# Performance work log

Measured on AMD Instinct MI355X. Metric: run time of the kernel, lower is better.

## Reference

```python
"""Hybrid bidirectional encoder layer (Hymba-style parallel head groups) applied to two request batches with shared weights.

Inputs: x_prompt (BATCH, SEQ, D_MODEL), x_sample (DEC_BATCH, DEC_SEQ, D_MODEL), per-layer weights with a leading DEPTH axis, final norm gain.
Outputs: (y_prompt (BATCH, SEQ, D_MODEL), y_sample (DEC_BATCH, DEC_SEQ, D_MODEL)).

Layer: h = x + W_out[ rms(A(xn)) * gA ; rms(B(xn)) * gB ],  xn = rmsnorm(x)
       A = LongNet mixture of dilated sliding windows (128,1),(512,4),(2048,16), centred, combined by softmax denominators
       B = banded windowed GQA (+-128) with per-head sink logit
       both with ALiBi -m_h*|t-s|
       y = h + PEER(rmsnorm(h));  final rmsnorm.
"""
import math
import jax, jax.numpy as jnp
from jax import lax

D_MODEL = 2048
BATCH = 4
SEQ = 4096
DEPTH = 1
DEC_BATCH = 1
DEC_SEQ = 8192

HEAD_DIM = 64
N_HEADS_A = 16
N_HEADS_B = 16
N_KV_B = 4
WIDTH_A = N_HEADS_A * HEAD_DIM
WIDTH_B = N_HEADS_B * HEAD_DIM
MIX_WIDTH = WIDTH_A + WIDTH_B
KV_WIDTH_B = N_KV_B * HEAD_DIM
IN_WIDTH = 3 * WIDTH_A + WIDTH_B + 2 * KV_WIDTH_B
DILATED_PATTERNS = ((128, 1), (512, 4), (2048, 16))
LOCAL_WINDOW = 128
PEER_HEADS = 8
PEER_NKEYS = 128
PEER_DKEY = 256
PEER_TOPK = 16
N_EXPERTS = PEER_NKEYS * PEER_NKEYS
TOKEN_CHUNK = 128
RMS_EPS = 1e-6
NEG = -1e30


def rmsnorm(x, g):
    xf = x.astype(jnp.float32)
    y = xf * lax.rsqrt(jnp.mean(xf * xf, axis=-1, keepdims=True) + RMS_EPS)
    return (y * g.astype(jnp.float32)).astype(x.dtype)


def alibi_slopes():
    n = N_HEADS_A + N_HEADS_B
    s = 2.0 ** (-8.0 * jnp.arange(1, n + 1, dtype=jnp.float32) / n)
    return s[0::2], s[1::2]


def banded_attn(q, k, v, slopes, half, step, sink=None):
    """Centred banded attention |t-s| <= half (in sequence units), blocks of `half` queries.
    q: [B,L,Hq,dh], k,v: [B,L,Hk,dh]; distance for ALiBi scaled by `step`.
    Returns out [B,L,Hq,dh] and log-denominator [B,L,Hq]."""
    B, L, Hq, dh = q.shape
    Hk = k.shape[2]
    G = Hq // Hk
    W = half
    nb = -(-L // W)
    Lp = nb * W
    pad = Lp - L
    q = jnp.pad(q, ((0, 0), (0, pad), (0, 0), (0, 0)))
    kp = jnp.pad(k, ((0, 0), (W, pad + W), (0, 0), (0, 0))).reshape(B, nb + 2, W, Hk, dh)
    vp = jnp.pad(v, ((0, 0), (W, pad + W), (0, 0), (0, 0))).reshape(B, nb + 2, W, Hk, dh)
    kwin = jnp.concatenate([kp[:, :-2], kp[:, 1:-1], kp[:, 2:]], axis=2)
    vwin = jnp.concatenate([vp[:, :-2], vp[:, 1:-1], vp[:, 2:]], axis=2)
    qb = q.reshape(B, nb, W, Hk, G, dh)
    s = jnp.einsum('bnqkgd,bnskd->bnkgqs', qb, kwin).astype(jnp.float32) / math.sqrt(dh)
    rel = jnp.arange(3 * W)[None, :] - W - jnp.arange(W)[:, None]
    kpos = jnp.arange(nb)[:, None] * W + jnp.arange(3 * W)[None, :] - W
    valid = (jnp.abs(rel) <= W)[None] & ((kpos >= 0) & (kpos < L))[:, None, :]
    dist = (jnp.abs(rel) * step).astype(jnp.float32)
    bias = -slopes.astype(jnp.float32).reshape(Hk, G)[:, :, None, None] * dist
    s = jnp.where(valid[None, :, None, None], s + bias[None, None], NEG)
    m = jnp.max(s, axis=-1)
    if sink is not None:
        sk = sink.astype(jnp.float32).reshape(Hk, G)[:, :, None]
        m = jnp.maximum(m, sk)
    e = jnp.exp(s - m[..., None])
    den = jnp.sum(e, axis=-1)
    if sink is not None:
        den = den + jnp.exp(sk - m)
    lse = m + jnp.log(den)
    p = e / den[..., None]
    o = jnp.einsum('bnkgqs,bnskd->bnqkgd', p.astype(vwin.dtype), vwin)
    o = o.reshape(B, Lp, Hq, dh)[:, :L]
    lse = lse.transpose(0, 1, 4, 2, 3).reshape(B, Lp, Hq)[:, :L]
    return o, lse


def dilated_attention(q, k, v, slopes):
    """LongNet mixture of centred dilated windows; keys gathered by stride via residue classes.
    q,k,v: [B,S,H,dh] -> [B,S,H,dh]"""
    B, S, H, dh = q.shape
    outs, lses = [], []
    for window, d in DILATED_PATTERNS:
        half = (window // 2) // d
        def split(t):
            return t.reshape(B, S // d, d, H, dh).transpose(0, 2, 1, 3, 4).reshape(B * d, S // d, H, dh)
        o, lse = banded_attn(split(q), split(k), split(v), slopes, half, d)
        outs.append(o.reshape(B, d, S // d, H, dh).transpose(0, 2, 1, 3, 4).reshape(B, S, H, dh).astype(jnp.float32))
        lses.append(lse.reshape(B, d, S // d, H).transpose(0, 2, 1, 3).reshape(B, S, H))
    w = jax.nn.softmax(jnp.stack(lses), axis=0)
    out = jnp.einsum('pbsh,pbshd->bshd', w, jnp.stack(outs))
    return out.astype(q.dtype)


def peer(h, w_pq, sub_keys, expert_u, expert_v):
    """Product-key single-neuron expert retrieval. h: [B,S,D] -> [B,S,D]"""
    B, S, D = h.shape
    T = B * S
    hc = h.reshape(T // TOKEN_CHUNK, TOKEN_CHUNK, D)
    K = PEER_TOPK

    def chunk(xc):
        C = xc.shape[0]
        q = (xc @ w_pq).reshape(C, PEER_HEADS, 2, PEER_DKEY // 2)
        sc = jnp.einsum('chpd,hpnd->chpn', q, sub_keys).astype(jnp.float32)
        v1, i1 = lax.top_k(sc[:, :, 0], K)
        v2, i2 = lax.top_k(sc[:, :, 1], K)
        cand = (v1[..., :, None] + v2[..., None, :]).reshape(C, PEER_HEADS, K * K)
        cid = (i1[..., :, None] * PEER_NKEYS + i2[..., None, :]).reshape(C, PEER_HEADS, K * K)
        top, pos = lax.top_k(cand, K)
        eid = jnp.take_along_axis(cid, pos, axis=-1)
        g = jax.nn.softmax(top, axis=-1)
        ue = expert_u[eid]
        act = jax.nn.gelu(jnp.einsum('cd,chkd->chk', xc, ue).astype(jnp.float32), approximate=False)
        ve = expert_v[eid]
        return jnp.einsum('chk,chkd->cd', (g * act).astype(xc.dtype), ve)

    return lax.map(chunk, hc).reshape(B, S, D)


def trunk(x, norm1_g, w_in, a_out_g, b_out_g, sink, w_out, norm2_g, w_pq, sub_keys, expert_u, expert_v, normf_g):
    B, S, _ = x.shape
    slopes_a, slopes_b = alibi_slopes()
    cuts = [WIDTH_A, 2 * WIDTH_A, 3 * WIDTH_A, 3 * WIDTH_A + WIDTH_B, 3 * WIDTH_A + WIDTH_B + KV_WIDTH_B]
    for l in range(DEPTH):
        xn = rmsnorm(x, norm1_g[l])
        proj = xn @ w_in[l]
        qa, ka, va, qb, kb, vb = jnp.split(proj, cuts, axis=-1)
        qa = qa.reshape(B, S, N_HEADS_A, HEAD_DIM)
        ka = ka.reshape(B, S, N_HEADS_A, HEAD_DIM)
        va = va.reshape(B, S, N_HEADS_A, HEAD_DIM)
        qb = qb.reshape(B, S, N_HEADS_B, HEAD_DIM)
        kb = kb.reshape(B, S, N_KV_B, HEAD_DIM)
        vb = vb.reshape(B, S, N_KV_B, HEAD_DIM)
        oa = dilated_attention(qa, ka, va, slopes_a).reshape(B, S, WIDTH_A)
        ob, _ = banded_attn(qb, kb, vb, slopes_b, LOCAL_WINDOW, 1, sink[l])
        ob = ob.reshape(B, S, WIDTH_B)
        mixed = jnp.concatenate([rmsnorm(oa, a_out_g[l]), rmsnorm(ob, b_out_g[l])], axis=-1)
        x = x + mixed @ w_out[l]
        x = x + peer(rmsnorm(x, norm2_g[l]), w_pq[l], sub_keys[l], expert_u[l], expert_v[l])
    return rmsnorm(x, normf_g)


def setup_inputs(seed: int = 0) -> dict:
    key = jax.random.key(seed)
    ks = jax.random.split(key, 16)
    f32 = jnp.float32
    D = D_MODEL
    nrm = lambda k, shape, sc: jax.random.normal(k, shape, f32) * sc
    return {
        "x_prompt": nrm(ks[0], (BATCH, SEQ, D), 1.0),
        "x_sample": nrm(ks[1], (DEC_BATCH, DEC_SEQ, D), 1.0),
        "norm1_g": 1.0 + nrm(ks[2], (DEPTH, D), 0.02),
        "w_in": nrm(ks[3], (DEPTH, D, IN_WIDTH), D ** -0.5),
        "a_out_g": 1.0 + nrm(ks[4], (DEPTH, WIDTH_A), 0.02),
        "b_out_g": 1.0 + nrm(ks[5], (DEPTH, WIDTH_B), 0.02),
        "sink": nrm(ks[6], (DEPTH, N_HEADS_B), 0.1),
        "w_out": nrm(ks[7], (DEPTH, MIX_WIDTH, D), MIX_WIDTH ** -0.5),
        "norm2_g": 1.0 + nrm(ks[8], (DEPTH, D), 0.02),
        "w_pq": nrm(ks[9], (DEPTH, D, PEER_HEADS * PEER_DKEY), D ** -0.5),
        "sub_keys": nrm(ks[10], (DEPTH, PEER_HEADS, 2, PEER_NKEYS, PEER_DKEY // 2), (PEER_DKEY // 2) ** -0.5),
        "expert_u": nrm(ks[11], (DEPTH, N_EXPERTS, D), D ** -0.5),
        "expert_v": nrm(ks[12], (DEPTH, N_EXPERTS, D), 0.1),
        "normf_g": 1.0 + nrm(ks[13], (D,), 0.02),
    }


def reference(x_prompt, x_sample, norm1_g, w_in, a_out_g, b_out_g, sink, w_out, norm2_g, w_pq, sub_keys, expert_u, expert_v, normf_g):
    y_prompt = trunk(x_prompt, norm1_g, w_in, a_out_g, b_out_g, sink, w_out, norm2_g, w_pq, sub_keys, expert_u, expert_v, normf_g)
    y_sample = trunk(x_sample, norm1_g, w_in, a_out_g, b_out_g, sink, w_out, norm2_g, w_pq, sub_keys, expert_u, expert_v, normf_g)
    return (y_prompt, y_sample)
```

## Files before the change

kernel.hip:

```cpp
#include <hip/hip_runtime.h>
#include <hip/hip_cooperative_groups.h>
#include <cstdio>
#include <cstdint>
namespace cg = cooperative_groups;

#ifndef PROBE_REP
#define PROBE_REP -1
#endif
#ifndef P4_I8
#define P4_I8 0
#endif
#ifndef P1_I8
#define P1_I8 1
#endif
#ifndef P5_I8
#define P5_I8 2
#endif
#ifndef P7A_INV
#define P7A_INV 1
#endif
#ifndef P7A_X2Q
#define P7A_X2Q 1
#endif
#ifndef MK_N_LAUNCHES
#define MK_N_LAUNCHES 1
#endif

__device__ __forceinline__ int fresh_lane() { int l; asm volatile("v_mbcnt_lo_u32_b32 %0, -1, 0\n\tv_mbcnt_hi_u32_b32 %0, -1, %0" : "=v"(l)); return l; }
namespace pg8 {
#define PG8_LAS __attribute__((address_space(3)))
typedef unsigned short bf16_t;
typedef short bf16x8 __attribute__((ext_vector_type(8)));
typedef float f32x4 __attribute__((ext_vector_type(4)));
typedef unsigned u32x4 __attribute__((ext_vector_type(4)));
typedef unsigned u32x2 __attribute__((ext_vector_type(2)));
typedef int i32x4 __attribute__((ext_vector_type(4)));
template <bool I8> struct AccT { typedef f32x4 type; };
template <> struct AccT<true> { typedef i32x4 type; };
template <bool I8> __device__ __forceinline__ typename AccT<I8>::type mma16(bf16x8 b, bf16x8 a, typename AccT<I8>::type c) {
    if constexpr (I8) return __builtin_amdgcn_mfma_i32_16x16x64_i8(__builtin_bit_cast(i32x4, b), __builtin_bit_cast(i32x4, a), c, 0, 0, 0);
    else return __builtin_amdgcn_mfma_f32_16x16x32_bf16(b, a, c, 0, 0, 0);
}
constexpr int BM = 256, BK = 64, HALF = 128, HTB = HALF * BK * 2, STAGE_BYTES = 8 * HTB, NXCD = 8, WGM = 8;

__host__ __device__ __forceinline__ int lds_byte(int r, int c) { const int st = (r >> 4) * 2 + (c >> 5), rr = r & 15, cc = c & 31, ob = rr * 64 + cc * 2; return st * 1024 + (ob ^ (((ob >> 9) & 1) << 5)); }
__host__ __device__ __forceinline__ void stage_rc(int b, int& R, int& C) { const int st = b / 1024, sb = b % 1024, swz = sb ^ (((sb >> 9) & 1) << 5); R = (st >> 1) * 16 + swz / 64; C = (st & 1) * 32 + (swz % 64) / 2; }
__host__ __device__ __forceinline__ int perm32(int rho) { const int n = rho >> 4, i = rho & 15; return 8 * (i >> 2) + 4 * n + (i & 3); }

struct Unit { int pm, pn; };
struct Gemm { const bf16_t* A; const bf16_t* Bt; int M, N, K; };

struct StaticOrder {
    int nM, nN, nwg, G, c;
    __host__ __device__ void init(int M, int N, int G_, int c_) { nM = M / BM; nN = N / BM; nwg = nM * nN; G = G_; c = c_; }
// ... 10 lines not shown
struct OneUnit { Unit u;
    __device__ __forceinline__ bool next(int i, Unit& o) const { if (i != 0) return false; o = u; return true; }
    __device__ __forceinline__ void a_ready(const Unit&) const {}
    __device__ __forceinline__ void done(const Unit&) const {}
};

__device__ __forceinline__ unsigned cvt_pk_bf16(float lo, float hi) { unsigned r; asm volatile("v_cvt_pk_bf16_f32 %0, %1, %2" : "=v"(r) : "v"(lo), "v"(hi)); return r; }

struct EpiBf16 {
    static constexpr bool PERM = true, AFTER_DRAIN = false, I8 = false;
    bf16_t* O; int ldc; const float* ss;
    float qscale;
    __device__ __forceinline__ void operator()(const f32x4 (&acc)[2][2][4][2], const Unit& u, int wr, int wc, int fr, int fq) const {
        const int row0 = u.pm * BM + wr * 64 + fr; const int col0 = u.pn * BM + wc * 32 + 8 * fq;
#pragma unroll
        for (int ai = 0; ai < 2; ++ai)
#pragma unroll
            for (int m = 0; m < 4; ++m) {
                const int r = row0 + ai * HALF + m * 16;
                float sc = (qscale != 0.f && (u.pn < 4 || (u.pn >= 12 && u.pn < 16))) ? qscale : 1.f;
                if (ss) { const f32x4* p = (const f32x4*)(ss + (size_t)r * 32); float s = 0.f;
#pragma unroll
                    for (int i = 0; i < 8; ++i) { const f32x4 v = p[i]; s += (v[0] + v[1]) + (v[2] + v[3]); }
                    sc *= 1.0f / sqrtf(s * (1.0f / 2048.0f) + 1e-6f); }
                bf16_t* rowp = O + (size_t)r * ldc + col0;
#pragma unroll
                for (int bj = 0; bj < 2; ++bj) { const f32x4 v0 = acc[ai][bj][m][0] * sc, v1 = acc[ai][bj][m][1] * sc;
                    u32x4 w; w.x = cvt_pk_bf16(v0[0], v0[1]); w.y = cvt_pk_bf16(v0[2], v0[3]); w.z = cvt_pk_bf16(v1[0], v1[1]); w.w = cvt_pk_bf16(v1[2], v1[3]);
                    *(u32x4*)(rowp + bj * HALF) = w; } }
    }
};
struct EpiBf16I8 {
    static constexpr bool PERM = true, AFTER_DRAIN = false, I8 = true;
    bf16_t* O; int ldc; const float* sa; const float* sw; float qscale;
    __device__ __forceinline__ void operator()(const i32x4 (&acc)[2][2][4][2], const Unit& u, int wr, int wc, int fr, int fq) const {
        const int row0 = u.pm * BM + wr * 64 + fr; const int col0 = u.pn * BM + wc * 32 + 8 * fq;
        f32x4 w0[2], w1[2]; float sav[8];
#pragma unroll
        for (int bj = 0; bj < 2; ++bj) { w0[bj] = *(const f32x4*)(sw + col0 + bj * HALF); w1[bj] = *(const f32x4*)(sw + col0 + bj * HALF + 4); }
#pragma unroll
        for (int i = 0; i < 8; ++i) sav[i] = sa[row0 + (i >> 2) * HALF + (i & 3) * 16];
#pragma unroll
        for (int ai = 0; ai < 2; ++ai)
#pragma unroll
            for (int m = 0; m < 4; ++m) {
                const int r = row0 + ai * HALF + m * 16;
                float sc = sav[4 * ai + m]; if (qscale != 0.f && (u.pn < 4 || (u.pn >= 12 && u.pn < 16))) sc *= qscale;
                bf16_t* rowp = O + (size_t)r * ldc + col0;
#pragma unroll
                for (int bj = 0; bj < 2; ++bj) { const i32x4 a0 = acc[ai][bj][m][0], a1 = acc[ai][bj][m][1];
                    const f32x4 v0 = (f32x4){(float)a0[0], (float)a0[1], (float)a0[2], (float)a0[3]} * w0[bj] * sc, v1 = (f32x4){(float)a1[0], (float)a1[1], (float)a1[2], (float)a1[3]} * w1[bj] * sc;
                    u32x4 w; w.x = cvt_pk_bf16(v0[0], v0[1]); w.y = cvt_pk_bf16(v0[2], v0[3]); w.z = cvt_pk_bf16(v1[0], v1[1]); w.w = cvt_pk_bf16(v1[2], v1[3]);
                    *(u32x4*)(rowp + bj * HALF) = w; } }
    }
};
struct EpiResid {
    static constexpr bool PERM = true, AFTER_DRAIN = false, I8 = false, XQ = (P5_I8 == 2);
    const float* xp; const float* xs; float* out; bf16_t* xb; float* ss; unsigned char* xq; const float* sx;
    __device__ __forceinline__ void operator()(const f32x4 (&acc)[2][2][4][2], const Unit& u, int wr, int wc, int fr, int fq) const {
        const int row0 = u.pm * BM + wr * 64 + fr; const int col0 = u.pn * BM + wc * 32 + 8 * fq;
        f32x4 xv[3][4];
#define EPR_ROW(it) (row0 + ((it) >> 2) * HALF + ((it) & 3) * 16)
#define EPR_LOAD(buf, it) do { const int r_ = EPR_ROW(it); const float* xrow_ = (r_ < 16384) ? (xp + (size_t)r_ * 2048) : (xs + (size_t)(r_ - 16384) * 2048); \
            _Pragma("unroll") for (int q_ = 0; q_ < 4; ++q_) xv[buf][q_] = *(const f32x4*)(xrow_ + col0 + (q_ >> 1) * HALF + (q_ & 1) * 4); } while (0)
        float sxv[8];
#pragma unroll
        for (int i = 0; i < 8; ++i) sxv[i] = XQ ? sx[EPR_ROW(i)] : 1.0f;
        EPR_LOAD(0, 0); EPR_LOAD(1, 1);
#pragma unroll
        for (int it = 0; it < 8; ++it) {
            const int ai = it >> 2, m = it & 3, r = EPR_ROW(it);
            if (it + 2 < 8) EPR_LOAD((it + 2) % 3, it + 2);
            float s = 0.f; const float qi = XQ ? 1.0f / sxv[it] : 0.f;
#pragma unroll
            for (int bj = 0; bj < 2; ++bj) { const int c = col0 + bj * HALF;
                const f32x4 v0 = acc[ai][bj][m][0] + xv[it % 3][bj * 2], v1 = acc[ai][bj][m][1] + xv[it % 3][bj * 2 + 1];
                u32x4 w; w.x = cvt_pk_bf16(v0[0], v0[1]); w.y = cvt_pk_bf16(v0[2], v0[3]); w.z = cvt_pk_bf16(v1[0], v1[1]); w.w = cvt_pk_bf16(v1[2], v1[3]);
                *(u32x4*)(xb + (size_t)r * 2048 + c) = w;
                if (XQ) { u32x2 p; p.x = 0; p.y = 0;
#pragma unroll
                    for (int e = 0; e < 4; ++e) { p.x |= ((unsigned)(int)__builtin_rintf(fminf(fmaxf(v0[e] * qi, -127.0f), 127.0f)) & 0xffu) << (8 * e); p.y |= ((unsigned)(int)__builtin_rintf(fminf(fmaxf(v1[e] * qi, -127.0f), 127.0f)) & 0xffu) << (8 * e); }
                    *(u32x2*)(xq + (size_t)r * 2048 + c) = p; }
                s += ((v0[0] * v0[0] + v0[1] * v0[1]) + (v0[2] * v0[2] + v0[3] * v0[3])) + ((v1[0] * v1[0] + v1[1] * v1[1]) + (v1[2] * v1[2] + v1[3] * v1[3])); }
            s += __shfl_xor(s, 16); s += __shfl_xor(s, 32);
            if (fq == 0) ss[(size_t)r * 32 + u.pn * 4 + wc] = s;
            asm volatile("" ::: "memory"); }
// ... 216 lines not shown
typedef float f32x2 __attribute__((ext_vector_type(2)));

typedef __bf16 bf16x2_t __attribute__((ext_vector_type(2)));
__device__ __forceinline__ unsigned pk2(float lo, float hi) { const f32x2 v = {lo, hi}; return __builtin_bit_cast(unsigned, __builtin_convertvector(v, bf16x2_t)); }
__device__ __forceinline__ float bflo(unsigned w) { return __builtin_bit_cast(float, w << 16); }
__device__ __forceinline__ float bfhi(unsigned w) { return __builtin_bit_cast(float, w & 0xffff0000u); }
__device__ __forceinline__ float wave_sum(float v) {
#pragma unroll
    for (int o = 1; o < 64; o <<= 1) v += __shfl_xor(v, o);
    return v;
}

struct Args { const float* in[14]; float* out; unsigned char* ws; int ph_lo, ph_hi; };

struct Frame {
    LAS unsigned char* lds; unsigned char* lds_g;
    int tid, lane, wave, vcu, G;
    const float *xp, *xs, *norm1_g, *w_in, *a_out_g, *b_out_g, *sink, *w_out, *norm2_g, *w_pq, *sub_keys, *expert_u, *expert_v, *normf_g;
    float* out; unsigned char* ws;
};


#define XB_TMO      128
#define XB_XCNT(j)  (256  + 64 * (j))
#define XB_XSUB(j)  (1280 + 64 * (j))
#define XB_XGEN(j)  (2304 + 64 * (j))
#define XB_TOP      3328
#define XB_TOPGEN   3392
#define XCD_BAR_WORDS 3456
#define XB_SPIN_CAP (1u << 22)
__device__ __forceinline__ unsigned xb_ld(unsigned* p)              { return __hip_atomic_load(p, __ATOMIC_RELAXED, __HIP_MEMORY_SCOPE_AGENT); }
__device__ __forceinline__ unsigned xb_add(unsigned* p, unsigned v) { return __hip_atomic_fetch_add(p, v, __ATOMIC_RELAXED, __HIP_MEMORY_SCOPE_AGENT); }
__device__ __forceinline__ unsigned xb_xcc_id() { return (unsigned)__builtin_amdgcn_s_getreg((3 << 11) | 20) & 0xFu; }
#define XB_SPIN(cond, bar) do { unsigned _sp = 0; while (cond) { __builtin_amdgcn_s_sleep(1); \
    if ((++_sp & 255u) == 0u) { if (xb_ld(&(bar)[XB_TMO])) break; if (_sp > XB_SPIN_CAP) { atomicAdd(&(bar)[XB_TMO], 1u); break; } } } } while (0)
struct XcdBarrier { unsigned* bar; unsigned x; volatile LAS unsigned* st; };
__device__ __forceinline__ XcdBarrier xcd_barrier_post(unsigned* bar, volatile LAS unsigned* st) {
    XcdBarrier b; b.bar = bar; b.x = xb_xcc_id(); b.st = st;
    if (threadIdx.x == 0) st[2] = xb_add(&bar[XB_XCNT(b.x)], 1u);
    return b;
}
__device__ __forceinline__ void xcd_barrier_complete(unsigned* bar, unsigned x, unsigned& nloc, unsigned& nx) {
    const unsigned G = gridDim.x * gridDim.y * gridDim.z;
    unsigned sum, cnt, mine, sp = 0u;
    for (;;) {
        sum = 0u; cnt = 0u; mine = 0u;
#pragma unroll
        for (unsigned j = 0; j < 16; ++j) { const unsigned c = xb_ld(&bar[XB_XCNT(j)]); sum += c; cnt += (c > 0u) ? 1u : 0u; mine = (j == x) ? c : mine; }
        if (sum == G) break;
        __builtin_amdgcn_s_sleep(1);
        if ((++sp & 255u) == 0u) { if (xb_ld(&bar[XB_TMO])) break; if (sp > XB_SPIN_CAP) { atomicAdd(&bar[XB_TMO], 1u); break; } }
    }
    nloc = mine > 0u ? mine : 1u; nx = cnt > 0u ? cnt : 1u;
}
__device__ __forceinline__ void xcd_barrier(const XcdBarrier& b) {
    asm volatile("s_waitcnt vmcnt(0)" ::: "memory");
    __syncthreads();
    if (threadIdx.x == 0) {
        unsigned* bar = b.bar;
        __builtin_amdgcn_s_waitcnt(0);
        unsigned nloc = b.st[0], nx = b.st[1];
        if (nloc == 0u) { xcd_barrier_complete(bar, b.x, nloc, nx); b.st[0] = nloc; b.st[1] = nx; }
        const unsigned old = xb_add(&bar[XB_XSUB(b.x)], 1u);
        const unsigned gen = old / nloc;
        if (old + 1u == (gen + 1u) * nloc) {
            __builtin_amdgcn_fence(__ATOMIC_RELEASE, "agent");
            asm volatile("s_waitcnt vmcnt(0)" ::: "memory");
// ... 61 lines not shown
#define P0_CMAX_ITEM(W, KS, CM, HASKS) P0_CMAX_ITEM_N(W, KS, CM, DM, HASKS)
#define P0_CMAX_ITEM_N(W, KS, CM, NN, HASKS) do { const int nblk_ = (NN) / 32, kb_ = r / nblk_, nb_ = r % nblk_; float mx_ = 0.f; \
            _Pragma("unroll 32") for (int i_ = 0; i_ < 32; ++i_) { const int k_ = 64 * kb_ + 2 * i_ + (lane >> 5); float v_ = (W)[(size_t)k_ * (NN) + 32 * nb_ + (lane & 31)]; if (HASKS) v_ *= ((const float*)(KS))[k_]; mx_ = fmaxf(mx_, fabsf(v_)); } \
            mx_ = fmaxf(mx_, __shfl_xor(mx_, 32)); \
            if (lane < 32) atomicMax((unsigned*)(F.ws + (CM)) + 32 * nb_ + lane, __builtin_bit_cast(unsigned, mx_)); } while (0)
#if P1_I8
        if (r < I_IN) { P0_CMAX_ITEM_N(F.w_in, (const float*)nullptr, WS_CMAX_IN, INW, 0); continue; } r -= I_IN;
#else
        if (r < I_IN) { p0_transpose_item<false>(F.w_in, DM, INW, WinT, nullptr, scr, r, lane); continue; } r -= I_IN;
#endif
#if P4_I8
        if (r < I_OUT) { P0_CMAX_ITEM(F.w_out, (const float*)nullptr, WS_CMAX, 0); continue; } r -= I_OUT;
#else
        if (r < I_OUT) { p0_transpose_item<false>(F.w_out, DM, DM, (bf16*)(F.ws + WS_WOUT), nullptr, scr, r, lane); continue; } r -= I_OUT;
#endif
#if P5_I8
        P0_CMAX_ITEM(F.w_pq, F.norm2_g, WS_CMAX2, 1); continue;
#endif
#if !P5_I8
        p0_transpose_item<true>(F.w_pq, DM, DM, WpqT, F.norm2_g, scr, r, lane);
#endif
    }
    { bf16* SK = (bf16*)(F.ws + WS_SK);
      for (int i = gw * 64 + lane; i < 65536; i += NGW * 64) { const f32x4 v = ((const f32x4*)F.sub_keys)[i]; v2u o; o.x = pk2(v[0], v[1]); o.y = pk2(v[2], v[3]); ((v2u*)SK)[i] = o; } }
    { unsigned char* U = F.ws + WS_U; unsigned char* V = F.ws + WS_V; float* US = (float*)(F.ws + WS_US); float* VS = (float*)(F.ws + WS_VS);
      float g2[32];
#pragma unroll
      for (int j = 0; j < 2; ++j)
#pragma unroll
          for (int q = 0; q < 4; ++q) { const f32x4 t = *(const f32x4*)(F.norm2_g + 1024 * j + 16 * lane + 4 * q); g2[16 * j + 4 * q] = t[0]; g2[16 * j + 4 * q + 1] = t[1]; g2[16 * j + 4 * q + 2] = t[2]; g2[16 * j + 4 * q + 3] = t[3]; }
#define P0_ROWSRC(row) (((row) < 16384 ? F.expert_u + (size_t)(row) * DM : F.expert_v + (size_t)((row) - 16384) * DM) + 16 * lane)
      f32x4 cur[8], nxt[8];
#define P0_ROWOF(n) ((((n) >> 4) * NGW + gw) * 16 + ((n) & 15))
      if (gw < 2048) { const float* s0 = P0_ROWSRC(P0_ROWOF(0));
#pragma unroll
          for (int q = 0; q < 8; ++q) cur[q] = *(const f32x4*)(s0 + 1024 * (q >> 2) + 4 * (q & 3)); }
#pragma unroll 1
      for (int n = 0; P0_ROWOF(n) < 32768; ++n) {
          const int row = P0_ROWOF(n);
          const bool isu = row < 16384; const int e = isu ? row : row - 16384;
          unsigned char* dst = (isu ? U : V) + (size_t)e * 128;
          { const int rn = (P0_ROWOF(n + 1) < 32768) ? P0_ROWOF(n + 1) : row; const float* sn = P0_ROWSRC(rn);
#pragma unroll
            for (int q = 0; q < 8; ++q) nxt[q] = *(const f32x4*)(sn + 1024 * (q >> 2) + 4 * (q & 3)); }
          float v[32]; float am = 0.f;
#pragma unroll
          for (int q = 0; q < 8; ++q)
#pragma unroll
              for (int c = 0; c < 4; ++c) { float x = cur[q][c]; if (isu) x *= g2[4 * q + c]; v[4 * q + c] = x; am = fmaxf(am, fabsf(x)); }
#pragma unroll
          for (int o = 1; o < 64; o <<= 1) am = fmaxf(am, __shfl_xor(am, o));
          const float inv = am > 0.f ? 127.0f / am : 0.f;
#pragma unroll
          for (int j = 0; j < 2; ++j) { v4u o;
#pragma unroll
              for (int q = 0; q < 4; ++q) { unsigned w = 0;
#pragma unroll
                  for (int c = 0; c < 4; ++c) { const int qi = (int)__builtin_rintf(v[16 * j + 4 * q + c] * inv); w |= ((unsigned)qi & 0xffu) << (8 * c); }
                  o[q] = w; }
#if P7A_INV
              if (isu) { const int cidx = lane + 64 * j;
                  *(v4u*)(U + (size_t)(cidx >> 4) * (1024 * 4096) + (size_t)(e >> 4) * 4096 + ((cidx & 15) >> 2) * 1024 + (((cidx & 3) << 4) + (e & 15)) * 16) = o; }
              else
#endif
              *(v4u*)(dst + (size_t)((lane >> 3) + 8 * j) * (16384 * 128) + 16 * (lane & 7)) = o; }
          if (lane == 0) (isu ? US : VS)[e] = am > 0.f ? am * (1.0f / 127.0f) : 1.0f;
#pragma unroll
          for (int q = 0; q < 8; ++q) cur[q] = nxt[q]; }
#undef P0_ROWSRC
#undef P0_ROWOF
    }
// ... 140 lines not shown
            f32x2 ps2 = {0.f, 0.f}; const f32x2 dd2 = {dd, dd};
#pragma unroll
            for (int rp = 0; rp < 8; ++rp) { f32x2 t; { const f32x2 in_ = {s[2 * rp], s[2 * rp + 1]}; asm("v_pk_add_f32 %0, %1, %2" : "=v"(t) : "v"(in_), "v"(dd2)); } t[0] = __builtin_amdgcn_exp2f(t[0]); t[1] = __builtin_amdgcn_exp2f(t[1]); s[2 * rp] = t[0]; s[2 * rp + 1] = t[1]; asm("v_pk_add_f32 %0, %1, %2" : "=v"(ps2) : "v"(ps2), "v"(t)); }
            lsum += ps2[0] + ps2[1];
            bf16x8 pf[2];
#pragma unroll
            for (int st = 0; st < 2; ++st) { v4u t; t.x = pk2(s[8 * st + 0], s[8 * st + 1]); t.y = pk2(s[8 * st + 2], s[8 * st + 3]); t.z = pk2(s[8 * st + 4], s[8 * st + 5]); t.w = pk2(s[8 * st + 6], s[8 * st + 7]); pf[st] = __builtin_bit_cast(bf16x8, t); }
#pragma unroll
            for (int st = 0; st < 2; ++st) {
                const bf16x8 v0 = (bf16x8){vlo[0][st][0], vlo[0][st][1], vlo[0][st][2], vlo[0][st][3], vhi[0][st][0], vhi[0][st][1], vhi[0][st][2], vhi[0][st][3]};
                const bf16x8 v1 = (bf16x8){vlo[1][st][0], vlo[1][st][1], vlo[1][st][2], vlo[1][st][3], vhi[1][st][0], vhi[1][st][1], vhi[1][st][2], vhi[1][st][3]};
                o0 = __builtin_amdgcn_mfma_f32_32x32x16_bf16(v0, pf[st], o0, 0, 0, 0);
                o1 = __builtin_amdgcn_mfma_f32_32x32x16_bf16(v1, pf[st], o1, 0, 0, 0); }
        } else {
#pragma unroll
            for (int ks = 0; ks < 4; ++ks) kf[ks] = *(const LAS bf16x8*)(kb + 4096 * jn + koff[ks]);
        }
    }
    lsum += __shfl_xor(lsum, 32);
    m_out = m; l_out = lsum;
}
__device__ __forceinline__ void att_store(bf16* orow, const f32x16& o0, const f32x16& o1, float scale, int hh) {
#pragma unroll
    for (int dt = 0; dt < 2; ++dt)
#pragma unroll
        for (int k = 0; k < 4; k += 2) {
            const f32x16& o = dt ? o1 : o0;
            const unsigned ax = pk2(o[4 * k] * scale, o[4 * k + 1] * scale), ay = pk2(o[4 * k + 2] * scale, o[4 * k + 3] * scale);
            const unsigned bx = pk2(o[4 * k + 4] * scale, o[4 * k + 5] * scale), by = pk2(o[4 * k + 6] * scale, o[4 * k + 7] * scale);
            const auto sx = __builtin_amdgcn_permlane32_swap(ax, bx, false, false), sy = __builtin_amdgcn_permlane32_swap(ay, by, false, false);
            v4u w; w.x = sx[0]; w.y = sy[0]; w.z = sx[1]; w.w = sy[1];
            *(v4u*)(orow + 32 * dt + 8 * (k + hh)) = w; }
}
template <int MODE  >
__device__ __forceinline__ void p2_attention(Frame& F) {
    const bf16* proj = (const bf16*)(F.ws + WS_PROJ);
    bf16* OB = (bf16*)(F.ws + WS_XN + (MODE >= 2 ? 48 * MiB : 0));
    unsigned char* outb = (unsigned char*)F.out;
    const int w = F.wave;
#define ATT_LOADKV(U) do { const int nk_ = (U).isB ? 512 : 384, iv0_ = (U).q0 - ((U).isB ? 128 : 64); \
        _Pragma("unroll") for (int it_ = 0; it_ < 8; ++it_) { const int idx_ = tid + it_ * NTHREADS, row_ = idx_ >> 3, ch_ = idx_ & 7, i_ = iv0_ + row_; const bool ok_ = (row_ < nk_) && (i_ >= 0) && (i_ < (U).Lsub); \
            const bf16* src_ = proj + (size_t)((U).rowbase + (U).r + (U).d * (ok_ ? i_ : 0)) * INW + ch_ * 8; \
            kk[it_] = ok_ ? *(const v4u*)(src_ + (U).kcol) : (v4u){0u, 0u, 0u, 0u}; vv[it_] = ok_ ? *(const v4u*)(src_ + (U).vcol) : (v4u){0u, 0u, 0u, 0u}; } } while (0)
#define ATT_WRITEKV(U) do { const int nk_ = (U).isB ? 512 : 384; const int row0_ = tid >> 3, ch_ = tid & 7;     \
        LAS unsigned char* kb_ = F.lds + ATT_KOFF + row0_ * 128 + ((ch_ ^ ((row0_ >> 1) & 7)) << 4); LAS unsigned char* vb_ = F.lds + ATT_VOFF + row0_ * 128 + ((ch_ ^ (((row0_ >> 1) & 1) << 2)) << 4); \
        _Pragma("unroll") for (int it_ = 0; it_ < 8; ++it_) { if (row0_ + 64 * it_ < nk_) { *(LAS v4u*)(kb_ + 8192 * it_) = kk[it_]; *(LAS v4u*)(vb_ + 8192 * it_) = vv[it_]; } } } while (0)
#define ATT_QLOAD(dst, U, h) do { const int tok_ = (U).rowbase + (U).r + (U).d * ((U).q0 + 32 * w + ql); const bf16* qp_ = proj + (size_t)tok_ * INW + (U).qcol + 64 * (h) + 8 * hh; \
        _Pragma("unroll") for (int ks_ = 0; ks_ < 4; ++ks_) dst[ks_] = *(const bf16x8*)(qp_ + 16 * ks_); } while (0)
    v4u kk[8], vv[8];
    const LAS unsigned char* Ks = F.lds + ATT_KOFF; const LAS unsigned char* Vs = F.lds + ATT_VOFF;
#pragma unroll 1
    for (int k = 0;; ++k) {
        const AttU cur = att_unit(F.vcu, F.G, k);
        if (!cur.valid) break;
        const int lane = fresh_lane();
        const int ql = lane & 31, hh = lane >> 5, tid = w * 64 + lane;
        bf16x8 qc[4];
        if (MODE == 0) ATT_QLOAD(qc, cur, 0);
        __syncthreads();
        if (MODE < 2) { ATT_LOADKV(cur); ATT_WRITEKV(cur); }
        __syncthreads();
        if (MODE == 1) continue;
#pragma unroll 1
        for (int h = 0; h < cur.nh; ++h) {
            if (MODE == 4) { const bf16* qp_ = proj + (size_t)ql * INW + 8 * hh;
#pragma unroll
                for (int ks_ = 0; ks_ < 4; ++ks_) qc[ks_] = *(const bf16x8*)(qp_ + 16 * ks_); }
            else if (MODE != 0 || h > 0) ATT_QLOAD(qc, cur, h);
            const int ln = lane;
            f32x16 o0, o1; float m, l;
            if (cur.isB) {
                const int hq = cur.head + h;
                const float slope = exp2f(-0.5f * (float)(hq + 1));
                att_wave<128, MODE == 6>(ln, w, Ks, Vs, cur.q0 - 128 + 32 * w, cur.Lsub, qc, slope * LOG2E, o0, o1, m, l, MODE == 5 ? 4 : 0, MODE == 5 ? 5 : 9);
                const int l2 = fresh_lane(), hh2 = l2 >> 5; const int tok0_ = cur.rowbase + cur.r + cur.d * (cur.q0 + 32 * w + (l2 & 31)); const int tok = (MODE >= 2) ? (tok0_ & 255) : tok0_;
                const float sk2 = F.sink[hq] * LOG2E; const float mf = fmaxf(m, sk2);
                const float sc = __builtin_amdgcn_exp2f(m - mf); const float den = l * sc + __builtin_amdgcn_exp2f(sk2 - mf);
                if (MODE >= 3) { const float z_ = sc / den; asm volatile("" :: "v"(o0), "v"(o1), "v"(z_)); }
                else att_store(OB + (size_t)tok * 1024 + hq * 64, o0, o1, sc / den, hh2);
            } else {
                const float slope = exp2f(-0.25f * (float)(2 * cur.head + 1));
                att_wave<64, MODE == 6>(ln, w, Ks, Vs, cur.q0 - 64 + 32 * w, cur.Lsub, qc, slope * (float)cur.d * LOG2E, o0, o1, m, l, MODE == 5 ? 2 : 0, MODE == 5 ? 3 : 5);
                const int l2 = fresh_lane(), hh2 = l2 >> 5; const int tok0_ = cur.rowbase + cur.r + cur.d * (cur.q0 + 32 * w + (l2 & 31)); const int tok = (MODE >= 2) ? (tok0_ & 255) : tok0_;
                bf16* OA = (MODE >= 2) ? (bf16*)(outb + 150 * MiB) : (bf16*)(outb + OUT_OA + (size_t)cur.p * OUT_OA_STRIDE);
                float* LSE = (MODE >= 2) ? (float*)(outb + 152 * MiB) : (float*)(outb + OUT_LSE + (size_t)cur.p * OUT_LSE_STRIDE);
                if (MODE >= 3) { const float z_ = m + l; asm volatile("" :: "v"(o0), "v"(o1), "v"(z_)); }
                else { att_store(OA + (size_t)tok * 1024 + cur.head * 64, o0, o1, 1.0f / l, hh2);
                    if (hh2 == 0) LSE[(size_t)tok * 16 + cur.head] = m + __builtin_amdgcn_logf(l); }
            }
        }
    }
#undef ATT_LOADKV
#undef ATT_WRITEKV
#undef ATT_QLOAD
    __syncthreads();
}

__device__ __forceinline__ void p3_finalize(Frame& F) {
    const int gw = F.vcu * NWAVES + F.wave, NGW = F.G * NWAVES, lane = fresh_lane();
    const unsigned char* outb = (const unsigned char*)F.out;
    const bf16* OB = (const bf16*)(F.ws + WS_XN);
    unsigned char* MIXQ = F.ws + WS_MIXED; float* SA = (float*)(F.ws + WS_SA); bf16* MIXED = (bf16*)(F.ws + WS_MIXED); (void)MIXQ; (void)SA; (void)MIXED;
    const int head = lane >> 2;
    f32x4 gaq[4], gbq[4];
#pragma unroll
    for (int q = 0; q < 4; ++q) { gaq[q] = *(const f32x4*)(F.a_out_g + 16 * lane + 4 * q); gbq[q] = *(const f32x4*)(F.b_out_g + 16 * lane + 4 * q); }
    for (int t = gw; t < NT_TOK; t += NGW) {
        float ls[3]; v4u oa[3][2];
#pragma unroll
        for (int p = 0; p < 3; ++p) { ls[p] = ((const float*)(outb + OUT_LSE + (size_t)p * OUT_LSE_STRIDE))[(size_t)t * 16 + head];
            const v4u* src = (const v4u*)((const bf16*)(outb + OUT_OA + (size_t)p * OUT_OA_STRIDE) + (size_t)t * 1024 + 16 * lane); oa[p][0] = src[0]; oa[p][1] = src[1]; }
        const v4u* sb = (const v4u*)(OB + (size_t)t * 1024 + 16 * lane); const v4u ob0 = sb[0], ob1 = sb[1];
        const float mx = fmaxf(fmaxf(ls[0], ls[1]), ls[2]);
        float w0 = __builtin_amdgcn_exp2f(ls[0] - mx), w1 = __builtin_amdgcn_exp2f(ls[1] - mx), w2 = __builtin_amdgcn_exp2f(ls[2] - mx);
        const float inv = 1.0f / (w0 + w1 + w2); w0 *= inv; w1 *= inv; w2 *= inv;
        float a[16], b[16]; float sa = 0.f, sbq = 0.f;
#pragma unroll
        for (int q = 0; q < 2; ++q)
#pragma unroll
            for (int e = 0; e < 4; ++e) {
                const unsigned x0 = oa[0][q][e], x1 = oa[1][q][e], x2 = oa[2][q][e], y = (q == 0 ? ob0 : ob1)[e];
                const float lo = w0 * bflo(x0) + w1 * bflo(x1) + w2 * bflo(x2), hi = w0 * bfhi(x0) + w1 * bfhi(x1) + w2 * bfhi(x2);
                a[q * 8 + e * 2] = lo; a[q * 8 + e * 2 + 1] = hi; sa += lo * lo + hi * hi;
                const float bl = bflo(y), bh = bfhi(y); b[q * 8 + e * 2] = bl; b[q * 8 + e * 2 + 1] = bh; sbq += bl * bl + bh * bh; }
        const float ra = 1.0f / sqrtf(wave_sum(sa) * (1.0f / 1024.0f) + RMS_EPS), rb = 1.0f / sqrtf(wave_sum(sbq) * (1.0f / 1024.0f) + RMS_EPS);
#if P4_I8
        float am = 0.f;
// ... 637 lines not shown
#pragma unroll
                for (int e = 0; e < 4; ++e) w |= ((unsigned)(int)__builtin_rintf(v[8 * j + 4 * q + e] * inv) & 0xffu) << (8 * e);
                o[q] = w; }
            *(v2u*)(X2Q + (size_t)t * DM + 512 * j + 8 * lane) = o; }
        if (lane == 0) SX[t] = am > 0.f ? am * (1.0f / 127.0f) : 1.0f;
#pragma unroll
        for (int j = 0; j < 4; ++j) cur[j] = nxt[j];
    }
}
__global__ void __launch_bounds__(NTHREADS, 2) hymba_fwd(Args args) {
    extern __shared__ __attribute__((aligned(16))) unsigned char lds[];
    Frame F;
    F.lds = (LAS unsigned char*)lds; F.lds_g = lds;
    F.tid = threadIdx.x; F.lane = F.tid & 63; F.wave = __builtin_amdgcn_readfirstlane(F.tid >> 6);
    F.G = gridDim.x; { const int bx = blockIdx.x; F.vcu = (F.G % 8 == 0) ? (bx % 8) * (F.G / 8) + bx / 8 : bx; }
    F.xp = args.in[0]; F.xs = args.in[1]; F.norm1_g = args.in[2]; F.w_in = args.in[3]; F.a_out_g = args.in[4]; F.b_out_g = args.in[5]; F.sink = args.in[6];
    F.w_out = args.in[7]; F.norm2_g = args.in[8]; F.w_pq = args.in[9]; F.sub_keys = args.in[10]; F.expert_u = args.in[11]; F.expert_v = args.in[12]; F.normf_g = args.in[13];
    F.out = args.out; F.ws = args.ws;
    volatile LAS unsigned* MISC = (volatile LAS unsigned*)(F.lds + MISC_OFF);
    if (F.tid < 32) MISC[F.tid] = 0u;
    __syncthreads();
    unsigned* bar = (unsigned*)(F.ws + WS_CTL);
    XcdBarrier xb = xcd_barrier_post(bar, MISC + 8);
#define GRID_BAR() xcd_barrier(xb)
#ifndef PROBE_REP
#define PROBE_REP -1
#endif
#define REPS(k) ((PROBE_REP == (k)) ? 3 : 1)
    for (int rep = 0; rep < REPS(0); ++rep) p0_prep(F);
    GRID_BAR();
    {
#if P1_I8
        pg8::Gemm g{(const bf16*)(F.ws + WS_XN), (const bf16*)(F.ws + WS_WIN), NT_TOK, INW, DM / 2}; pg8::StaticOrder S; S.init(NT_TOK, INW, F.G, (int)blockIdx.x);
        pg8::EpiBf16I8 E{(bf16*)(F.ws + WS_PROJ), INW, (const float*)(F.ws + WS_SXN), (const float*)(F.ws + WS_SWI), 0.125f * LOG2E};
        p1_quant_w<INW, false>(F, F.w_in, nullptr, (const float*)(F.ws + WS_CMAX_IN), F.ws + WS_WIN, (float*)(F.ws + WS_SWI));
        typedef pg8::EpiBf16I8 EpiP1;
#else
        pg8::Gemm g{(const bf16*)(F.ws + WS_XN), (const bf16*)(F.ws + WS_WIN), NT_TOK, INW, DM}; pg8::StaticOrder S; S.init(NT_TOK, INW, F.G, (int)blockIdx.x);
        pg8::EpiBf16 E{(bf16*)(F.ws + WS_PROJ), INW, nullptr, 0.125f * LOG2E};
        typedef pg8::EpiBf16 EpiP1;
#endif
#if P4_I8
        p1_quant_w<DM, false>(F, F.w_out, nullptr, (const float*)(F.ws + WS_CMAX), F.ws + WS_WOUT, (float*)(F.ws + WS_SWO));
#endif
#if P1_I8
        GRID_BAR();
#else
        __syncthreads();
#endif
        for (int rep = 0; rep < REPS(1); ++rep) pg8::gemm_phase<EpiP1, pg8::StaticOrder, true, true>(F.lds, g, S, E, F.wave);
    }
    GRID_BAR();
    p2_attention<0>(F);
#if PROBE_REP == 21
    p2_attention<1>(F); p2_attention<1>(F);
#elif PROBE_REP == 22
    p2_attention<2>(F); p2_attention<2>(F);
#elif PROBE_REP == 23
    p2_attention<3>(F); p2_attention<3>(F);
#elif PROBE_REP == 24
    p2_attention<4>(F); p2_attention<4>(F);
#elif PROBE_REP == 25
    p2_attention<5>(F); p2_attention<5>(F);
#elif PROBE_REP == 26
    p2_attention<6>(F); p2_attention<6>(F);
#elif PROBE_REP == 2
    p2_attention<0>(F); p2_attention<0>(F);
// ... 99 lines not shown
```

Measured before the change: 1.889 ms.

## Overlap PEER expert table quantisation with attention and store projections head-major

Moves the int8 quantisation of the expert_u/expert_v tables out of the prep phase and interleaves it with the K/V tile loads in the attention phase, finishing any leftover rows after the attention loop. The in-projection epilogue now writes its output in a head-major layout so attention Q/K/V loads read contiguous 64-wide head slices. The barrier spin sleep is also lengthened. The aim is to hide the table-conversion memory traffic behind attention and to improve load locality. In exchange, attention blocks take on extra register and LDS pressure, and the new path depends on the int8 projection path being enabled.

```diff
diff --git a/kernel.hip b/kernel.hip
--- a/kernel.hip
+++ b/kernel.hip
@@ -20,6 +20,7 @@
 #define P7A_INV 1
 #endif
 #ifndef P7A_X2Q
+#define TAB_P2 1
 #define P7A_X2Q 1
 #endif
 #ifndef MK_N_LAUNCHES
@@ -96,7 +97,7 @@
 };
 struct EpiBf16I8 {
     static constexpr bool PERM = true, AFTER_DRAIN = false, I8 = true;
-    bf16_t* O; int ldc; const float* sa; const float* sw; float qscale;
+    bf16_t* O; int ldc; const float* sa; const float* sw; float qscale; int hm_rows;
     __device__ __forceinline__ void operator()(const i32x4 (&acc)[2][2][4][2], const Unit& u, int wr, int wc, int fr, int fq) const {
         const int row0 = u.pm * BM + wr * 64 + fr; const int col0 = u.pn * BM + wc * 32 + 8 * fq;
         f32x4 w0[2], w1[2]; float sav[8];
@@ -115,7 +116,8 @@
                 for (int bj = 0; bj < 2; ++bj) { const i32x4 a0 = acc[ai][bj][m][0], a1 = acc[ai][bj][m][1];
                     const f32x4 v0 = (f32x4){(float)a0[0], (float)a0[1], (float)a0[2], (float)a0[3]} * w0[bj] * sc, v1 = (f32x4){(float)a1[0], (float)a1[1], (float)a1[2], (float)a1[3]} * w1[bj] * sc;
                     u32x4 w; w.x = cvt_pk_bf16(v0[0], v0[1]); w.y = cvt_pk_bf16(v0[2], v0[3]); w.z = cvt_pk_bf16(v1[0], v1[1]); w.w = cvt_pk_bf16(v1[2], v1[3]);
-                    *(u32x4*)(rowp + bj * HALF) = w; } }
+                    if (hm_rows) { const int c = col0 + bj * HALF; *(u32x4*)(O + ((size_t)(c >> 6) * hm_rows + r) * 64 + (c & 63)) = w; }
+                    else *(u32x4*)(rowp + bj * HALF) = w; } }
     }
 };
 struct EpiResid {
@@ -398,7 +400,7 @@
 __device__ __forceinline__ unsigned xb_ld(unsigned* p)              { return __hip_atomic_load(p, __ATOMIC_RELAXED, __HIP_MEMORY_SCOPE_AGENT); }
 __device__ __forceinline__ unsigned xb_add(unsigned* p, unsigned v) { return __hip_atomic_fetch_add(p, v, __ATOMIC_RELAXED, __HIP_MEMORY_SCOPE_AGENT); }
 __device__ __forceinline__ unsigned xb_xcc_id() { return (unsigned)__builtin_amdgcn_s_getreg((3 << 11) | 20) & 0xFu; }
-#define XB_SPIN(cond, bar) do { unsigned _sp = 0; while (cond) { __builtin_amdgcn_s_sleep(1); \
+#define XB_SPIN(cond, bar) do { unsigned _sp = 0; while (cond) { __builtin_amdgcn_s_sleep(8); \
     if ((++_sp & 255u) == 0u) { if (xb_ld(&(bar)[XB_TMO])) break; if (_sp > XB_SPIN_CAP) { atomicAdd(&(bar)[XB_TMO], 1u); break; } } } } while (0)
 struct XcdBarrier { unsigned* bar; unsigned x; volatile LAS unsigned* st; };
 __device__ __forceinline__ XcdBarrier xcd_barrier_post(unsigned* bar, volatile LAS unsigned* st) {
@@ -526,11 +528,11 @@
 #define P0_ROWSRC(row) (((row) < 16384 ? F.expert_u + (size_t)(row) * DM : F.expert_v + (size_t)((row) - 16384) * DM) + 16 * lane)
       f32x4 cur[8], nxt[8];
 #define P0_ROWOF(n) ((((n) >> 4) * NGW + gw) * 16 + ((n) & 15))
-      if (gw < 2048) { const float* s0 = P0_ROWSRC(P0_ROWOF(0));
+      if (!TAB_P2 && gw < 2048) { const float* s0 = P0_ROWSRC(P0_ROWOF(0));
 #pragma unroll
           for (int q = 0; q < 8; ++q) cur[q] = *(const f32x4*)(s0 + 1024 * (q >> 2) + 4 * (q & 3)); }
 #pragma unroll 1
-      for (int n = 0; P0_ROWOF(n) < 32768; ++n) {
+      for (int n = 0; !TAB_P2 && P0_ROWOF(n) < 32768; ++n) {
           const int row = P0_ROWOF(n);
           const bool isu = row < 16384; const int e = isu ? row : row - 16384;
           unsigned char* dst = (isu ? U : V) + (size_t)e * 128;
@@ -737,23 +739,63 @@
             v4u w; w.x = sx[0]; w.y = sy[0]; w.z = sx[1]; w.w = sy[1];
             *(v4u*)(orow + 32 * dt + 8 * (k + hh)) = w; }
 }
+__device__ __forceinline__ void tab_load(const Frame& F, int row, int lane, f32x4 (&t)[8]) {
+    const float* s0 = (row < 16384 ? F.expert_u + (size_t)row * DM : F.expert_v + (size_t)(row - 16384) * DM) + 16 * lane;
+#pragma unroll
+    for (int q = 0; q < 8; ++q) t[q] = *(const f32x4*)(s0 + 1024 * (q >> 2) + 4 * (q & 3));
+}
+__device__ __forceinline__ void tab_finish(const Frame& F, int row, int lane, const f32x4 (&t)[8], const LAS float* gl  ) {
+    const bool isu = row < 16384; const int e = isu ? row : row - 16384;
+    float v[32]; float am = 0.f;
+    if (isu) {
+#pragma unroll
+        for (int q = 0; q < 8; ++q) { const f32x4 g = *(const LAS f32x4*)(gl + 1024 * (q >> 2) + 16 * lane + 4 * (q & 3));
+#pragma unroll
+            for (int c = 0; c < 4; ++c) { const float x = t[q][c] * g[c]; v[4 * q + c] = x; am = fmaxf(am, fabsf(x)); } } }
+    else {
+#pragma unroll
+        for (int q = 0; q < 8; ++q)
+#pragma unroll
+            for (int c = 0; c < 4; ++c) { const float x = t[q][c]; v[4 * q + c] = x; am = fmaxf(am, fabsf(x)); } }
+#pragma unroll
+    for (int o = 1; o < 64; o <<= 1) am = fmaxf(am, __shfl_xor(am, o));
+    const float inv = am > 0.f ? 127.0f / am : 0.f;
+    unsigned char* U = F.ws + WS_U; unsigned char* V = F.ws + WS_V;
+#pragma unroll
+    for (int j = 0; j < 2; ++j) { v4u o;
+#pragma unroll
+        for (int q = 0; q < 4; ++q) { unsigned w = 0;
+#pragma unroll
+            for (int c = 0; c < 4; ++c) { const int qi = (int)__builtin_rintf(v[16 * j + 4 * q + c] * inv); w |= ((unsigned)qi & 0xffu) << (8 * c); }
+            o[q] = w; }
+        if (isu) { const int cidx = lane + 64 * j;
+            *(v4u*)(U + (size_t)(cidx >> 4) * (1024 * 4096) + (size_t)(e >> 4) * 4096 + ((cidx & 15) >> 2) * 1024 + (((cidx & 3) << 4) + (e & 15)) * 16) = o; }
+        else *(v4u*)(V + (size_t)e * 128 + (size_t)((lane >> 3) + 8 * j) * (16384 * 128) + 16 * (lane & 7)) = o; }
+    if (lane == 0) ((float*)(F.ws + (isu ? WS_US : WS_VS)))[e] = am > 0.f ? am * (1.0f / 127.0f) : 1.0f;
+}
 template <int MODE  >
 __device__ __forceinline__ void p2_attention(Frame& F) {
     const bf16* proj = (const bf16*)(F.ws + WS_PROJ);
     bf16* OB = (bf16*)(F.ws + WS_XN + (MODE >= 2 ? 48 * MiB : 0));
     unsigned char* outb = (unsigned char*)F.out;
     const int w = F.wave;
+    static_assert(P1_I8 == 1, "the attention phase reads the head-major projection buffer that only the int8 in-projection epilogue writes");
 #define ATT_LOADKV(U) do { const int nk_ = (U).isB ? 512 : 384, iv0_ = (U).q0 - ((U).isB ? 128 : 64); \
         _Pragma("unroll") for (int it_ = 0; it_ < 8; ++it_) { const int idx_ = tid + it_ * NTHREADS, row_ = idx_ >> 3, ch_ = idx_ & 7, i_ = iv0_ + row_; const bool ok_ = (row_ < nk_) && (i_ >= 0) && (i_ < (U).Lsub); \
-            const bf16* src_ = proj + (size_t)((U).rowbase + (U).r + (U).d * (ok_ ? i_ : 0)) * INW + ch_ * 8; \
-            kk[it_] = ok_ ? *(const v4u*)(src_ + (U).kcol) : (v4u){0u, 0u, 0u, 0u}; vv[it_] = ok_ ? *(const v4u*)(src_ + (U).vcol) : (v4u){0u, 0u, 0u, 0u}; } } while (0)
+            const size_t to_ = (size_t)((U).rowbase + (U).r + (U).d * (ok_ ? i_ : 0)) * 64 + ch_ * 8;     \
+            kk[it_] = ok_ ? *(const v4u*)(proj + (size_t)((U).kcol >> 6) * ((size_t)NT_TOK * 64) + to_) : (v4u){0u, 0u, 0u, 0u}; vv[it_] = ok_ ? *(const v4u*)(proj + (size_t)((U).vcol >> 6) * ((size_t)NT_TOK * 64) + to_) : (v4u){0u, 0u, 0u, 0u}; } } while (0)
 #define ATT_WRITEKV(U) do { const int nk_ = (U).isB ? 512 : 384; const int row0_ = tid >> 3, ch_ = tid & 7;     \
         LAS unsigned char* kb_ = F.lds + ATT_KOFF + row0_ * 128 + ((ch_ ^ ((row0_ >> 1) & 7)) << 4); LAS unsigned char* vb_ = F.lds + ATT_VOFF + row0_ * 128 + ((ch_ ^ (((row0_ >> 1) & 1) << 2)) << 4); \
         _Pragma("unroll") for (int it_ = 0; it_ < 8; ++it_) { if (row0_ + 64 * it_ < nk_) { *(LAS v4u*)(kb_ + 8192 * it_) = kk[it_]; *(LAS v4u*)(vb_ + 8192 * it_) = vv[it_]; } } } while (0)
-#define ATT_QLOAD(dst, U, h) do { const int tok_ = (U).rowbase + (U).r + (U).d * ((U).q0 + 32 * w + ql); const bf16* qp_ = proj + (size_t)tok_ * INW + (U).qcol + 64 * (h) + 8 * hh; \
+#define ATT_QLOAD(dst, U, h) do { const int tok_ = (U).rowbase + (U).r + (U).d * ((U).q0 + 32 * w + ql); const bf16* qp_ = proj + (size_t)(((U).qcol >> 6) + (h)) * ((size_t)NT_TOK * 64) + (size_t)tok_ * 64 + 8 * hh; \
         _Pragma("unroll") for (int ks_ = 0; ks_ < 4; ++ks_) dst[ks_] = *(const bf16x8*)(qp_ + 16 * ks_); } while (0)
     v4u kk[8], vv[8];
     const LAS unsigned char* Ks = F.lds + ATT_KOFF; const LAS unsigned char* Vs = F.lds + ATT_VOFF;
+    const int gwt = F.vcu * NWAVES + w, NGWT = F.G * NWAVES; int kdone = 0;
+    const LAS float* gl = (const LAS float*)(F.lds + 131072 + 1024);
+#define TAB_VW(s) (gwt + ((s) >> 4) * NGWT)
+#define TAB_ROW(s) ((((s) & 8) ? 16384 : 0) + (TAB_VW(s) >> 1) * 16 + (TAB_VW(s) & 1) * 8 + ((s) & 7))
+    if (TAB_P2 && MODE == 0) { const int t_ = w * 64 + fresh_lane(); *(LAS f32x4*)(F.lds + 131072 + 1024 + t_ * 16) = *(const f32x4*)(F.norm2_g + t_ * 4); __syncthreads(); }
 #pragma unroll 1
     for (int k = 0;; ++k) {
         const AttU cur = att_unit(F.vcu, F.G, k);
@@ -762,9 +804,17 @@
         const int ql = lane & 31, hh = lane >> 5, tid = w * 64 + lane;
         bf16x8 qc[4];
         if (MODE == 0) ATT_QLOAD(qc, cur, 0);
+        if (TAB_P2 && MODE == 0 && TAB_VW(k) < 2048) {
+            f32x4 trow[8]; const int row = TAB_ROW(k);
+            tab_load(F, row, lane, trow);
+            __syncthreads();
+            ATT_LOADKV(cur); tab_finish(F, row, lane, trow, gl); ATT_WRITEKV(cur);
+        } else {
+            __syncthreads();
+            if (MODE < 2) { ATT_LOADKV(cur); ATT_WRITEKV(cur); }
+        }
         __syncthreads();
-        if (MODE < 2) { ATT_LOADKV(cur); ATT_WRITEKV(cur); }
-        __syncthreads();
+        kdone = k + 1;
         if (MODE == 1) continue;
 #pragma unroll 1
         for (int h = 0; h < cur.nh; ++h) {
@@ -798,6 +848,12 @@
 #undef ATT_LOADKV
 #undef ATT_WRITEKV
 #undef ATT_QLOAD
+    if (TAB_P2 && MODE == 0) {
+        const int lane = fresh_lane();
+#pragma unroll 1
+        for (int n = kdone; TAB_VW(n) < 2048; ++n) { f32x4 trow[8]; tab_load(F, TAB_ROW(n), lane, trow); tab_finish(F, TAB_ROW(n), lane, trow, gl); } }
+#undef TAB_VW
+#undef TAB_ROW
     __syncthreads();
 }
 
@@ -1501,7 +1557,7 @@
     {
 #if P1_I8
         pg8::Gemm g{(const bf16*)(F.ws + WS_XN), (const bf16*)(F.ws + WS_WIN), NT_TOK, INW, DM / 2}; pg8::StaticOrder S; S.init(NT_TOK, INW, F.G, (int)blockIdx.x);
-        pg8::EpiBf16I8 E{(bf16*)(F.ws + WS_PROJ), INW, (const float*)(F.ws + WS_SXN), (const float*)(F.ws + WS_SWI), 0.125f * LOG2E};
+        pg8::EpiBf16I8 E{(bf16*)(F.ws + WS_PROJ), INW, (const float*)(F.ws + WS_SXN), (const float*)(F.ws + WS_SWI), 0.125f * LOG2E, NT_TOK};
         p1_quant_w<INW, false>(F, F.w_in, nullptr, (const float*)(F.ws + WS_CMAX_IN), F.ws + WS_WIN, (float*)(F.ws + WS_SWI));
         typedef pg8::EpiBf16I8 EpiP1;
 #else
```

Result: faster. 1.834 ms (-2.9%).
